# Performance work log

Measured on AMD Instinct MI355X. Metric: run time of the kernel, lower is better.

## Reference

```python
"""Two layers of a bidirectional hybrid encoder trunk with parallel head groups.

Each layer: RMSNorm -> one combined input projection whose columns are split
among three token-mixer head groups that all read the same normalised input:
  A) bidirectional gated linear attention (GLA, chunked, low-rank per-key decay)
  B) bidirectional HGRN2 gated linear recurrence with state expansion and a
     learned per-layer forget-gate lower bound that grows with depth
  C) multi-head latent attention (low-rank q / kv latents, decoupled rotary key)
The three group outputs are concatenated over head groups and mapped by one
output projection, then a residual add; then RMSNorm -> SwiGLU FFN -> residual.
A final RMSNorm closes the trunk.

Inputs:  x (BATCH, SEQ, D_MODEL) float32, positions (BATCH, SEQ) int32, weights.
Output:  (BATCH, SEQ, D_MODEL).
"""
import jax, jax.numpy as jnp
from jax import lax
import numpy as np

D_MODEL = 2048
BATCH = 2
SEQ = 16384
DEPTH = 2

GLA_HEADS = 4
GLA_DK = 64
GLA_DV = 128
GLA_GATE_RANK = 16
GLA_GATE_TEMP = 16.0
HGRN_HEADS = 4
HGRN_DK = 128
HGRN_DV = 128
MLA_HEADS = 8
MLA_Q_RANK = 512
MLA_KV_RANK = 512
MLA_NOPE = 128
MLA_ROPE = 64
MLA_DV = 128
ROPE_THETA = 10000.0
GLA_WIDTH = GLA_HEADS * GLA_DV
HGRN_WIDTH = HGRN_HEADS * HGRN_DV
MLA_WIDTH = MLA_HEADS * MLA_DV
MIX_WIDTH = GLA_WIDTH + HGRN_WIDTH + MLA_WIDTH
IN_SPLITS = (
    GLA_HEADS * GLA_DK,
    GLA_HEADS * GLA_DK,
    GLA_WIDTH,
    GLA_GATE_RANK,
    GLA_GATE_RANK,
    GLA_WIDTH,
    HGRN_HEADS * HGRN_DK,
    HGRN_HEADS * HGRN_DK,
    HGRN_HEADS * HGRN_DK,
    HGRN_WIDTH,
    HGRN_WIDTH,
    MLA_Q_RANK,
    MLA_KV_RANK,
    MLA_ROPE,
)
D_IN = sum(IN_SPLITS)
D_FF = ((8 * D_MODEL // 3 + 255) // 256) * 256
CHUNK = 64
Q_BLOCK = 128
EPS = 1e-6


def rmsnorm(x, g):
    xf = x.astype(jnp.float32)
    y = xf * lax.rsqrt(jnp.mean(xf * xf, axis=-1, keepdims=True) + EPS) * g.astype(jnp.float32)
    return y.astype(x.dtype)


def to_heads(a, n_heads):
    b, t, _ = a.shape
    return a.reshape(b, t, n_heads, -1).transpose(0, 2, 1, 3).astype(jnp.float32)


def chunk_gated_scan(q, k, v, log_g):
    """S_t = diag(exp(log_g_t)) S_{t-1} + k_t^T v_t ; o_t = q_t S_t, chunkwise.
    q, k, log_g: (B, H, T, dk); v: (B, H, T, dv); float32."""
    b, h, t, dk = q.shape
    dv = v.shape[-1]
    n = t // CHUNK

    def to_chunks(a):
        return a.reshape(b, h, n, CHUNK, a.shape[-1]).transpose(2, 0, 1, 3, 4)

    qc, kc, vc = to_chunks(q), to_chunks(k), to_chunks(v)
    gc = jnp.cumsum(to_chunks(log_g), axis=3)
    mask = jnp.tril(jnp.ones((CHUNK, CHUNK), dtype=bool))

    def step(state, inp):
        q_, k_, v_, g_ = inp
        diff = g_[:, :, :, None, :] - g_[:, :, None, :, :]
        decay = jnp.exp(jnp.where(mask[:, :, None], diff, -jnp.inf))
        att = jnp.einsum('bhid,bhjd,bhijd->bhij', q_, k_, decay)
        o = (jnp.einsum('bhij,bhjv->bhiv', att, v_)
             + jnp.einsum('bhid,bhdv->bhiv', q_ * jnp.exp(g_), state))
        g_last = g_[:, :, -1:, :]
        k_dec = k_ * jnp.exp(g_last - g_)
        state = (state * jnp.exp(g_last[:, :, 0, :])[..., None]
                 + jnp.einsum('bhjd,bhjv->bhdv', k_dec, v_))
        return state, o

    s0 = jnp.zeros((b, h, dk, dv), jnp.float32)
    _, o = lax.scan(step, s0, (qc, kc, vc, gc))
    return o.transpose(1, 2, 0, 3, 4).reshape(b, h, t, dv)


def bidir_gated(q, k_f, k_b, v, lg_f, lg_b):
    def flip(a):
        return jnp.flip(a, axis=2)
    o_f = chunk_gated_scan(q, k_f, v, lg_f)
    o_b = flip(chunk_gated_scan(flip(q), flip(k_b), flip(v), flip(lg_b)))
    return o_f + o_b


def gated_out_norm(o, u_g, gain, n_heads):
    b, h, t, dv = o.shape
    o = o.transpose(0, 2, 1, 3)
    g = u_g.astype(jnp.float32).reshape(b, t, h, dv)
    return (rmsnorm(o, gain) * jax.nn.silu(g)).reshape(b, t, h * dv)


def gla_mixer(u_q, u_k, u_v, u_af, u_ab, u_g, gate_up, gate_bias, out_norm):
    q = to_heads(u_q, GLA_HEADS) * (GLA_DK ** -0.5)
    k = to_heads(u_k, GLA_HEADS)
    v = to_heads(u_v, GLA_HEADS)

    def log_decay(u_a, d):
        z = u_a.astype(jnp.float32) @ gate_up[d].astype(jnp.float32) + gate_bias[d].astype(jnp.float32)
        return to_heads(jax.nn.log_sigmoid(z) / GLA_GATE_TEMP, GLA_HEADS)

    o = bidir_gated(q, k, k, v, log_decay(u_af, 0), log_decay(u_ab, 1))
    return gated_out_norm(o, u_g, out_norm, GLA_HEADS).astype(u_q.dtype)


def hgrn2_mixer(u_q, u_ff, u_fb, u_i, u_g, lower_bound, out_norm):
    q = to_heads(jax.nn.silu(u_q.astype(jnp.float32)), HGRN_HEADS)
    v = to_heads(u_i, HGRN_HEADS)

    def gates(u_f, lb):
        z = to_heads(u_f, HGRN_HEADS)
        lb = lb.reshape(1, HGRN_HEADS, 1, HGRN_DK)
        key = (1.0 - lb) * jax.nn.sigmoid(-z)
        log_f = jnp.logaddexp(jnp.log(lb), jnp.log1p(-lb) + jax.nn.log_sigmoid(z))
        return key, log_f

    k_f, lf_f = gates(u_ff, lower_bound[0])
    k_b, lf_b = gates(u_fb, lower_bound[1])
    o = bidir_gated(q, k_f, k_b, v, lf_f, lf_b)
    return gated_out_norm(o, u_g, out_norm, HGRN_HEADS).astype(u_q.dtype)


def rope(x, cos, sin):
    x1, x2 = jnp.split(x, 2, axis=-1)
    return jnp.concatenate([x1 * cos - x2 * sin, x2 * cos + x1 * sin], axis=-1)


def mla_mixer(u_cq, u_ckv, u_kr, cos, sin, qa_norm, w_qb, kva_norm, w_kvb):
    b, t, _ = u_cq.shape
    dqk = MLA_NOPE + MLA_ROPE
    q = (rmsnorm(u_cq, qa_norm) @ w_qb).reshape(b, t, MLA_HEADS, dqk)
    q_rope = rope(q[..., MLA_NOPE:], cos[:, :, None, :], sin[:, :, None, :])
    q = jnp.concatenate([q[..., :MLA_NOPE], q_rope], axis=-1)
    kv = (rmsnorm(u_ckv, kva_norm) @ w_kvb).reshape(b, t, MLA_HEADS, MLA_NOPE + MLA_DV)
    k_rope = rope(u_kr, cos, sin)
    k = jnp.concatenate(
        [kv[..., :MLA_NOPE], jnp.broadcast_to(k_rope[:, :, None, :], (b, t, MLA_HEADS, MLA_ROPE))], axis=-1)
    kh = k.transpose(0, 2, 1, 3)
    vh = kv[..., MLA_NOPE:].transpose(0, 2, 1, 3)
    scale = dqk ** -0.5
    nb = t // Q_BLOCK
    qb = q.reshape(b, nb, Q_BLOCK, MLA_HEADS, dqk).transpose(1, 0, 3, 2, 4)

    def attend(qi):
        s = jnp.einsum('bhqd,bhkd->bhqk', qi, kh).astype(jnp.float32) * scale
        p = jax.nn.softmax(s, axis=-1).astype(vh.dtype)
        return jnp.einsum('bhqk,bhkd->bhqd', p, vh)

    o = lax.map(attend, qb)
    return o.transpose(1, 0, 3, 2, 4).reshape(b, t, MLA_WIDTH)


def swiglu(h, w1, w3, w2):
    return (jax.nn.silu(h @ w1) * (h @ w3)) @ w2


def setup_inputs(seed: int = 0) -> dict:
    key = jax.random.key(seed)
    ks = jax.random.split(key, 20)
    f32 = jnp.float32

    def nrm(k, shape, fan_in):
        return jax.random.normal(k, shape, f32) * (fan_in ** -0.5)

    def gain(k, shape):
        return 1.0 + 0.02 * jax.random.normal(k, shape, f32)

    x = jax.random.normal(ks[0], (BATCH, SEQ, D_MODEL), f32)
    offsets = jax.random.randint(ks[1], (BATCH, 1), 0, 4096)
    positions = (jnp.arange(SEQ, dtype=jnp.int32)[None, :] + offsets).astype(jnp.int32)
    return {
        "x": x,
        "positions": positions,
        "w_in": nrm(ks[2], (DEPTH, D_MODEL, D_IN), D_MODEL),
        "gla_gate_up": nrm(ks[3], (DEPTH, 2, GLA_GATE_RANK, GLA_HEADS * GLA_DK), GLA_GATE_RANK),
        "gla_gate_bias": 0.1 * jax.random.normal(ks[4], (DEPTH, 2, GLA_HEADS * GLA_DK), f32),
        "gla_out_norm": gain(ks[5], (DEPTH, GLA_DV)),
        "hgrn_lb_logits": 0.5 * jax.random.normal(ks[6], (2, DEPTH, HGRN_HEADS * HGRN_DK), f32),
        "hgrn_out_norm": gain(ks[7], (DEPTH, HGRN_DV)),
        "mla_qa_norm": gain(ks[8], (DEPTH, MLA_Q_RANK)),
        "mla_w_qb": nrm(ks[9], (DEPTH, MLA_Q_RANK, MLA_HEADS * (MLA_NOPE + MLA_ROPE)), MLA_Q_RANK),
        "mla_kva_norm": gain(ks[10], (DEPTH, MLA_KV_RANK)),
        "mla_w_kvb": nrm(ks[11], (DEPTH, MLA_KV_RANK, MLA_HEADS * (MLA_NOPE + MLA_DV)), MLA_KV_RANK),
        "w_out": nrm(ks[12], (DEPTH, MIX_WIDTH, D_MODEL), MIX_WIDTH),
        "norm_mix": gain(ks[13], (DEPTH, D_MODEL)),
        "norm_ffn": gain(ks[14], (DEPTH, D_MODEL)),
        "ffn_w1": nrm(ks[15], (DEPTH, D_MODEL, D_FF), D_MODEL),
        "ffn_w3": nrm(ks[16], (DEPTH, D_MODEL, D_FF), D_MODEL),
        "ffn_w2": nrm(ks[17], (DEPTH, D_FF, D_MODEL), D_FF),
        "norm_final": gain(ks[18], (D_MODEL,)),
    }


def reference(x, positions, w_in, gla_gate_up, gla_gate_bias, gla_out_norm, hgrn_lb_logits,
              hgrn_out_norm, mla_qa_norm, mla_w_qb, mla_kva_norm, mla_w_kvb, w_out,
              norm_mix, norm_ffn, ffn_w1, ffn_w3, ffn_w2, norm_final):
    inv_freq = 1.0 / (ROPE_THETA ** (jnp.arange(0, MLA_ROPE, 2, dtype=jnp.float32) / MLA_ROPE))
    ang = positions.astype(jnp.float32)[..., None] * inv_freq
    cos = jnp.cos(ang).astype(x.dtype)
    sin = jnp.sin(ang).astype(x.dtype)
    lb_cum = jnp.cumsum(jax.nn.softmax(hgrn_lb_logits.astype(jnp.float32), axis=1), axis=1)
    lower_bounds = lb_cum - lb_cum[:, :1]
    split_idx = np.cumsum(IN_SPLITS)[:-1].tolist()

    h = x
    for l in range(DEPTH):
        u = rmsnorm(h, norm_mix[l]) @ w_in[l]
        (gq, gk, gv, gaf, gab, gg, hq, hff, hfb, hi, hg, cq, ckv, kr) = jnp.split(u, split_idx, axis=-1)
        y_gla = gla_mixer(gq, gk, gv, gaf, gab, gg, gla_gate_up[l], gla_gate_bias[l], gla_out_norm[l])
        y_hgrn = hgrn2_mixer(hq, hff, hfb, hi, hg, lower_bounds[:, l], hgrn_out_norm[l])
        y_mla = mla_mixer(cq, ckv, kr, cos, sin, mla_qa_norm[l], mla_w_qb[l], mla_kva_norm[l], mla_w_kvb[l])
        mixed = jnp.concatenate([y_gla, y_hgrn, y_mla.astype(h.dtype)], axis=-1)
        h = h + mixed @ w_out[l]
        h = h + swiglu(rmsnorm(h, norm_ffn[l]), ffn_w1[l], ffn_w3[l], ffn_w2[l])
    return rmsnorm(h, norm_final)
```

## Files before the change

### kernel.hip

```cpp
#include <hip/hip_runtime.h>
#include <hip/hip_cooperative_groups.h>
#include <cstdint>
#include <cstdio>
namespace cg = cooperative_groups;
#ifndef PH_ATT
#define PH_ATT 1
#endif
#ifndef PH_S1
#define PH_S1 1
#endif
#ifndef PH_S2
#define PH_S2 1
#endif
#ifndef PH_S3
#define PH_S3 1
#endif
#ifndef PH_GEMM
#define PH_GEMM 63
#endif
#ifndef PH_MISC
#define PH_MISC 1
#endif

#define LAS __attribute__((address_space(3)))
typedef unsigned short bf16_t;
typedef short bf16x8 __attribute__((ext_vector_type(8)));
typedef short s16x4 __attribute__((ext_vector_type(4)));
typedef float f32x2 __attribute__((ext_vector_type(2)));
typedef float f32x4 __attribute__((ext_vector_type(4)));
typedef float f32x16 __attribute__((ext_vector_type(16)));
typedef unsigned u32x2 __attribute__((ext_vector_type(2)));
typedef unsigned u32x4 __attribute__((ext_vector_type(4)));

constexpr int NB = 2, T = 16384, M = NB * T, DM = 2048, DIN = 5216, DINP = 5376, DFF = 5632, DEPTH = 2;
constexpr int C_GQ = 0, C_GK = 256, C_GV = 512, C_GAF = 1024, C_GAB = 1040, C_GG = 1056, C_HQ = 1568, C_HFF = 2080, C_HFB = 2592, C_HI = 3104, C_HG = 3616,
              C_CQ = 4128, C_CKV = 4640, C_KR = 5152;
constexpr float EPS = 1e-6f;
constexpr int NCH = T / 64;
constexpr size_t MiB = 1048576;
constexpr size_t WS_WIN = 0, WS_WQB = 21 * MiB, WS_WKVB = WS_WQB + 3 * MiB / 2, WS_WOUT = WS_WKVB + 2 * MiB, WS_W13 = WS_WOUT + 8 * MiB, WS_W2 = WS_W13 + 44 * MiB;
constexpr size_t WS_XN = 99 * MiB, WS_U = 227 * MiB, WS_Q = 563 * MiB, WS_KN = 659 * MiB, WS_V = 723 * MiB, WS_KR = 787 * MiB, WS_SG = 791 * MiB, WS_SH = 855 * MiB,
                 WS_DG = 983 * MiB, WS_DH = 984 * MiB, WS_COS = 986 * MiB, WS_SIN = 990 * MiB, WS_LB = 994 * MiB, WS_BAR = 995 * MiB, WS_END = 996 * MiB, WS_HID = WS_U;
static_assert(WS_W2 + 22 * MiB <= WS_XN, "weights");
constexpr int LDS_BYTES = 131072;

struct KArgs { const void* in[19]; float* out; unsigned char* ws; };

__device__ __forceinline__ float bf2f(unsigned v) { return __uint_as_float(v << 16); }
__device__ __forceinline__ unsigned f2bf(float f) { unsigned u = __float_as_uint(f); return (u + 0x7fffu + ((u >> 16) & 1u)) >> 16; }
__device__ __forceinline__ unsigned pk2(float lo, float hi) { return f2bf(lo) | (f2bf(hi) << 16); }
typedef __bf16 bf16x2_t __attribute__((ext_vector_type(2)));
__device__ __forceinline__ unsigned cvt_pk_bf16(float lo, float hi) { f32x2 v = {lo, hi}; bf16x2_t b = __builtin_convertvector(v, bf16x2_t); return __builtin_bit_cast(unsigned, b); }
__device__ __forceinline__ float wave_sum(float v) {
#pragma unroll
    for (int o = 1; o < 64; o <<= 1) v += __shfl_xor(v, o);
    return v;
}
__device__ __forceinline__ unsigned char* opq(unsigned char* q) { asm volatile("" : "+s"(q)); return q; }
__device__ __forceinline__ int opaque_tid() { int t = threadIdx.x; asm volatile("" : "+v"(t)); return t; }
#define DBGF(ws_, cond_, bit_) do { if (cond_) atomicOr((unsigned*)((ws_) + WS_BAR) + 32, (unsigned)(bit_)); } while (0)
__device__ __forceinline__ bool badf(float v) { return !(fabsf(v) < 1e30f); }
__device__ __forceinline__ float sigmoid_(float z) { return 1.f / (1.f + __expf(-z)); }
__device__ __forceinline__ float silu_(float z) { return z * sigmoid_(z); }
__device__ __forceinline__ float logsigmoid_(float z) { return fminf(z, 0.f) - log1pf(__expf(-fabsf(z))); }
__device__ __forceinline__ void unpack8(bf16x8 v, float* f) {
#pragma unroll
    for (int e = 0; e < 8; ++e) f[e] = bf2f((unsigned)(unsigned short)v[e]);
}
__device__ __forceinline__ bf16x8 pack8(const float* f) {
    u32x4 w = {cvt_pk_bf16(f[0], f[1]), cvt_pk_bf16(f[2], f[3]), cvt_pk_bf16(f[4], f[5]), cvt_pk_bf16(f[6], f[7])};
    return __builtin_bit_cast(bf16x8, w);
}

namespace pg8 {
#define PG8_LAS __attribute__((address_space(3)))
constexpr int BM = 256, BK = 64, HALF = 128, HTB = HALF * BK * 2, STAGE_BYTES = 8 * HTB, NXCD = 8, WGM = 8;
__host__ __device__ __forceinline__ int lds_byte(int r, int c) { const int st = (r >> 4) * 2 + (c >> 5), rr = r & 15, cc = c & 31, ob = rr * 64 + cc * 2; return st * 1024 + (ob ^ (((ob >> 9) & 1) << 5)); }
__host__ __device__ __forceinline__ void stage_rc(int b, int& R, int& C) { const int st = b / 1024, sb = b % 1024, swz = sb ^ (((sb >> 9) & 1) << 5); R = (st >> 1) * 16 + swz / 64; C = (st & 1) * 32 + (swz % 64) / 2; }
__host__ __device__ __forceinline__ int perm32(int rho) { const int n = rho >> 4, i = rho & 15; return 8 * (i >> 2) + 4 * n + (i & 3); }
struct Unit { int pm, pn; };
struct Gemm { const bf16_t* A; const bf16_t* Bt; int M, N, K, lda, ldb; };
struct StaticOrder {
    int nM, nN, nwg, G, c;
    __host__ __device__ void init(int M_, int N_, int G_, int c_) { nM = M_ / BM; nN = N_ / BM; nwg = nM * nN; G = G_; c = c_; }
    __host__ __device__ bool next(int i, Unit& u) const {
        const long L = (long)i * G + c; if (L >= nwg) return false;
        int wgid = (int)L; { const int q = nwg / NXCD, r = nwg % NXCD, xcd = wgid % NXCD, off = wgid / NXCD; wgid = (xcd < r ? xcd * (q + 1) : r * (q + 1) + (xcd - r) * q) + off; }
// ... 381 lines not shown
    } else {
        const int i = tid >> 3, d8 = tid & 7;
        const bf16_t* ur = u + (tok0 + i) * DINP;
        float ua[16]; unpack8(*(const bf16x8*)(ur + (dir ? C_GAB : C_GAF)), ua); unpack8(*(const bf16x8*)(ur + (dir ? C_GAB : C_GAF) + 8), ua + 8);
        const float* up = (const float*)a.in[3] + (size_t)((l * 2 + dir) * 16) * 256 + h * 64 + d8 * 8;
        const float* bs = (const float*)a.in[4] + (l * 2 + dir) * 256 + h * 64 + d8 * 8;
        f32x4 z0 = *(const f32x4*)bs, z1 = *(const f32x4*)(bs + 4);
#pragma unroll
        for (int r = 0; r < 16; ++r) { z0 += ua[r] * *(const f32x4*)(up + r * 256); z1 += ua[r] * *(const f32x4*)(up + r * 256 + 4); }
        f32x4 g0, g1;
#pragma unroll
        for (int e = 0; e < 4; ++e) { g0[e] = logsigmoid_(z0[e]) * (1.f / 16.f); g1[e] = logsigmoid_(z1[e]) * (1.f / 16.f); }
        *(LAS f32x4*)(G + i * C::LDG + d8 * 8) = g0; *(LAS f32x4*)(G + i * C::LDG + d8 * 8 + 4) = g1;
        *(LAS bf16x8*)(Kb + i * C::LDK_ + d8 * 8) = *(const bf16x8*)(ur + C_GK + h * 64 + d8 * 8);
    }
}
template <int TYPE>
__device__ __forceinline__ void cumsum_g(int dir, LAS unsigned char* lds, int tid) {
    using C = Cfg<TYPE>; constexpr int NSEG = 512 / C::DK, SEGL = 64 / NSEG;
    LAS float* G = (LAS float*)(lds + SC_G); LAS float* SG = (LAS float*)(lds + SC_SEG);
    const int d = tid % C::DK, seg = tid / C::DK;
    __syncthreads();
    float run = 0.f;
#pragma unroll
    for (int ii = 0; ii < SEGL; ++ii) { const int i = seg * SEGL + (dir ? SEGL - 1 - ii : ii); run += G[i * C::LDG + d]; G[i * C::LDG + d] = run; }
    SG[seg * 128 + d] = run;
    __syncthreads();
    float off = 0.f;
#pragma unroll
    for (int s = 0; s < NSEG; ++s) { const bool before = dir ? (s > seg) : (s < seg); if (before) off += SG[s * 128 + d]; }
#pragma unroll
    for (int ii = 0; ii < SEGL; ++ii) { const int i = seg * SEGL + ii; G[i * C::LDG + d] += off; }
    __syncthreads();
}
__device__ __forceinline__ void load_vT(const bf16_t* vsrc, LAS unsigned char* lds, int tid, unsigned char* wsd) {
    LAS bf16_t* VT = (LAS bf16_t*)(lds + SC_VT);
#pragma unroll
    for (int e2 = 0; e2 < 2; ++e2) { const int task = tid + 512 * e2, i = task & 63, v8 = task >> 6;
        const bf16x8 x = *(const bf16x8*)(vsrc + (size_t)i * DINP + v8 * 8);
#pragma unroll
        for (int e = 0; e < 8; ++e) { VT[(v8 * 8 + e) * LDT + i] = (bf16_t)x[e]; } }
}

template <int TYPE>
__device__ __forceinline__ void pass1_item(const KArgs& a, int l, int item, LAS unsigned char* lds) {
    unsigned char* const wsb = opq(a.ws);
    const int tid = opaque_tid();
    using C = Cfg<TYPE>; constexpr int DK = C::DK;
    const int c = item & (NCH - 1), dir = (item >> 8) & 1, h = (item >> 9) & 3, b = item >> 11;
    const size_t tok0 = (size_t)b * T + (size_t)c * 64;
    const bf16_t* u = (const bf16_t*)(wsb + WS_U);
    const int wid = tid >> 6, lane = tid & 63, fr = lane & 15, fq = lane >> 4;
    __syncthreads();
    load_lg_k<TYPE>(a, l, h, dir, tok0, lds, tid);
    load_vT(u + tok0 * DINP + (TYPE ? C_HI : C_GV) + h * 128, lds, tid, wsb);
    cumsum_g<TYPE>(dir, lds, tid);
    LAS float* G = (LAS float*)(lds + SC_G); LAS bf16_t* Kb = (LAS bf16_t*)(lds + SC_K); LAS bf16_t* KDT = (LAS bf16_t*)(lds + SC_KDT); LAS bf16_t* VT = (LAS bf16_t*)(lds + SC_VT);
    const int last = dir ? 0 : 63;
    float* Dout = (float*)(wsb + (TYPE ? WS_DH : WS_DG)) + (size_t)item * DK;
#pragma unroll
    for (int e2 = 0; e2 < DK / 64; ++e2) { const int task = tid + 512 * e2, i = task & 63, d8 = task >> 6;
        const f32x4 g0 = *(LAS f32x4*)(G + i * C::LDG + d8 * 8), g1 = *(LAS f32x4*)(G + i * C::LDG + d8 * 8 + 4);
        const f32x4 t0 = *(LAS f32x4*)(G + last * C::LDG + d8 * 8), t1 = *(LAS f32x4*)(G + last * C::LDG + d8 * 8 + 4);
        float kk[8]; unpack8(*(LAS bf16x8*)(Kb + i * C::LDK_ + d8 * 8), kk);
#pragma unroll
        for (int e = 0; e < 8; ++e) { const float gg = e < 4 ? g0[e] : g1[e - 4], tt = e < 4 ? t0[e] : t1[e - 4];
            KDT[(d8 * 8 + e) * LDT + i] = (bf16_t)f2bf(kk[e] * __expf(tt - gg)); }
        if (i == 0) { *(f32x4*)(Dout + d8 * 8) = (f32x4){__expf(t0[0]), __expf(t0[1]), __expf(t0[2]), __expf(t0[3])};
                      *(f32x4*)(Dout + d8 * 8 + 4) = (f32x4){__expf(t1[0]), __expf(t1[1]), __expf(t1[2]), __expf(t1[3])}; } }
    __syncthreads();
    bf16_t* ST = (bf16_t*)(wsb + (TYPE ? WS_SH : WS_SG)) + (size_t)item * 128 * DK;
    const bf16x8 b0 = *(LAS bf16x8*)(VT + (wid * 16 + fr) * LDT + fq * 8), b1 = *(LAS bf16x8*)(VT + (wid * 16 + fr) * LDT + 32 + fq * 8);
#pragma unroll
    for (int dt = 0; dt < DK / 16; ++dt) {
        const bf16x8 a0 = *(LAS bf16x8*)(KDT + (dt * 16 + fr) * LDT + fq * 8), a1 = *(LAS bf16x8*)(KDT + (dt * 16 + fr) * LDT + 32 + fq * 8);
        f32x4 acc = {0.f, 0.f, 0.f, 0.f};
        acc = __builtin_amdgcn_mfma_f32_16x16x32_bf16(a0, b0, acc, 0, 0, 0);
        acc = __builtin_amdgcn_mfma_f32_16x16x32_bf16(a1, b1, acc, 0, 0, 0);
        u32x2 w; w.x = cvt_pk_bf16(acc[0], acc[1]); w.y = cvt_pk_bf16(acc[2], acc[3]);
        *(u32x2*)(ST + (size_t)(wid * 16 + fr) * DK + dt * 16 + fq * 4) = w;
    }
}

template <int TYPE>
__device__ __forceinline__ void pass2_task(const KArgs& a, int task) {
    unsigned char* const wsb = opq(a.ws);
    constexpr int DK = Cfg<TYPE>::DK, PPI = 128 * DK / 2;
    const int chain = task / PPI, e = task % PPI, dir = chain & 1, d = (2 * e) % DK;
    unsigned* ST = (unsigned*)(wsb + (TYPE ? WS_SH : WS_SG)) + (size_t)chain * NCH * PPI + e;
    const float* Dp = (const float*)(wsb + (TYPE ? WS_DH : WS_DG)) + (size_t)chain * NCH * DK + d;
    float s0 = 0.f, s1 = 0.f;
    for (int sb = 0; sb < NCH; sb += 8) {
        unsigned uv[8]; f32x2 dv[8];
#pragma unroll
        for (int k = 0; k < 8; ++k) { const int ci = dir ? NCH - 1 - (sb + k) : sb + k; uv[k] = ST[(size_t)ci * PPI]; dv[k] = *(const f32x2*)(Dp + (size_t)ci * DK); }
#pragma unroll
        for (int k = 0; k < 8; ++k) { const int ci = dir ? NCH - 1 - (sb + k) : sb + k;
            ST[(size_t)ci * PPI] = pk2(s0, s1);
            s0 = dv[k][0] * s0 + bf2f(uv[k] & 0xffffu); s1 = dv[k][1] * s1 + bf2f(uv[k] >> 16); }
    }
}

template <int TYPE>
__device__ __forceinline__ void pass3_item(const KArgs& a, int l, int item, LAS unsigned char* lds) {
    unsigned char* const wsb = opq(a.ws);
    const int tid = opaque_tid();
    using C = Cfg<TYPE>; constexpr int DK = C::DK;
    const int c = item & (NCH - 1), h = (item >> 8) & 3, b = item >> 10;
    const size_t tok0 = (size_t)b * T + (size_t)c * 64;
    const bf16_t* u = (const bf16_t*)(wsb + WS_U);
    const int wid = tid >> 6, lane = tid & 63, fr = lane & 15, fq = lane >> 4;
    LAS float* G = (LAS float*)(lds + SC_G); LAS bf16_t* Kb = (LAS bf16_t*)(lds + SC_K); LAS bf16_t* QT = (LAS bf16_t*)(lds + SC_QT); LAS bf16_t* QG = (LAS bf16_t*)(lds + SC_QG);
    LAS bf16_t* VT = (LAS bf16_t*)(lds + SC_VT); LAS bf16_t* P = (LAS bf16_t*)(lds + SC_P); LAS float* RSQ = (LAS float*)(lds + SC_RSQ);
    __syncthreads();
    load_vT(u + tok0 * DINP + (TYPE ? C_HI : C_GV) + h * 128, lds, tid, wsb);
    f32x4 o[4];
#pragma unroll
    for (int it = 0; it < 4; ++it) o[it] = (f32x4){0.f, 0.f, 0.f, 0.f};
#pragma unroll 1
    for (int dir = 0; dir < 2; ++dir) {
        const int sitem = ((b * 4 + h) * 2 + dir) * NCH + c;
        const bf16_t* ST = (const bf16_t*)(wsb + (TYPE ? WS_SH : WS_SG)) + (size_t)sitem * 128 * DK + (size_t)(wid * 16 + fr) * DK + fq * 8;
        bf16x8 sf[DK / 32];
#pragma unroll
        for (int ks = 0; ks < DK / 32; ++ks) sf[ks] = *(const bf16x8*)(ST + ks * 32);
        if (dir) __syncthreads();
        load_lg_k<TYPE>(a, l, h, dir, tok0, lds, tid);
        cumsum_g<TYPE>(dir, lds, tid);
#pragma unroll
        for (int e2 = 0; e2 < DK / 64; ++e2) { const int task = tid + 512 * e2, i = task / C::ND8, d8 = task % C::ND8;
            const f32x4 g0 = *(LAS f32x4*)(G + i * C::LDG + d8 * 8), g1 = *(LAS f32x4*)(G + i * C::LDG + d8 * 8 + 4);
            const f32x4 m0 = *(LAS f32x4*)(G + 32 * C::LDG + d8 * 8), m1 = *(LAS f32x4*)(G + 32 * C::LDG + d8 * 8 + 4);
            float kk[8], qq[8], qt[8], qg[8]; unpack8(*(LAS bf16x8*)(Kb + i * C::LDK_ + d8 * 8), kk);
            unpack8(*(const bf16x8*)(u + (tok0 + i) * DINP + (TYPE ? C_HQ + h * 128 : C_GQ + h * 64) + d8 * 8), qq);
#pragma unroll
            for (int e = 0; e < 8; ++e) { const float gg = e < 4 ? g0[e] : g1[e - 4], gm = e < 4 ? m0[e] : m1[e - 4];
                const float q = TYPE ? silu_(qq[e]) : qq[e] * 0.125f;
                qt[e] = q * __expf(gg - gm); qg[e] = q * __expf(gg); kk[e] = kk[e] * __expf(gm - gg); }
            *(LAS bf16x8*)(QT + i * C::LDK_ + d8 * 8) = pack8(qt); *(LAS bf16x8*)(QG + i * C::LDK_ + d8 * 8) = pack8(qg); *(LAS bf16x8*)(Kb + i * C::LDK_ + d8 * 8) = pack8(kk); }
        __syncthreads();
        { const int it = wid >> 1;
#pragma unroll
          for (int jj = 0; jj < 2; ++jj) { const int jt = 2 * (wid & 1) + jj;
            f32x4 acc = {0.f, 0.f, 0.f, 0.f};
#pragma unroll
            for (int ks = 0; ks < DK / 32; ++ks) {
                const bf16x8 af = *(LAS bf16x8*)(QT + (it * 16 + fr) * C::LDK_ + ks * 32 + fq * 8), bfr = *(LAS bf16x8*)(Kb + (jt * 16 + fr) * C::LDK_ + ks * 32 + fq * 8);
                acc = __builtin_amdgcn_mfma_f32_16x16x32_bf16(af, bfr, acc, 0, 0, 0); }
#pragma unroll
            for (int r = 0; r < 4; ++r) { const int i = it * 16 + fq * 4 + r, j = jt * 16 + fr; const bool keep = dir ? (j >= i) : (j <= i);
                P[i * LDT + j] = (bf16_t)f2bf(keep ? acc[r] : 0.f); } } }
        __syncthreads();
        const bf16x8 vb0 = *(LAS bf16x8*)(VT + (wid * 16 + fr) * LDT + fq * 8), vb1 = *(LAS bf16x8*)(VT + (wid * 16 + fr) * LDT + 32 + fq * 8);
#pragma unroll
        for (int it = 0; it < 4; ++it) {
            const bf16x8 p0 = *(LAS bf16x8*)(P + (it * 16 + fr) * LDT + fq * 8), p1 = *(LAS bf16x8*)(P + (it * 16 + fr) * LDT + 32 + fq * 8);
            o[it] = __builtin_amdgcn_mfma_f32_16x16x32_bf16(p0, vb0, o[it], 0, 0, 0);
            o[it] = __builtin_amdgcn_mfma_f32_16x16x32_bf16(p1, vb1, o[it], 0, 0, 0);
#pragma unroll
            for (int ks = 0; ks < DK / 32; ++ks) { const bf16x8 af = *(LAS bf16x8*)(QG + (it * 16 + fr) * C::LDK_ + ks * 32 + fq * 8);
                o[it] = __builtin_amdgcn_mfma_f32_16x16x32_bf16(af, sf[ks], o[it], 0, 0, 0); }
        }
    }
#pragma unroll
    for (int it = 0; it < 4; ++it)
#pragma unroll
        for (int r = 0; r < 4; ++r) { float s = o[it][r] * o[it][r]; s += __shfl_xor(s, 1); s += __shfl_xor(s, 2); s += __shfl_xor(s, 4); s += __shfl_xor(s, 8);
            if (fr == 0) RSQ[wid * 64 + it * 16 + fq * 4 + r] = s; }
    __syncthreads();
    const float gain = ((const float*)a.in[TYPE ? 7 : 5])[l * 128 + wid * 16 + fr];
    bf16_t* mix = (bf16_t*)(wsb + WS_XN);
#pragma unroll
    for (int it = 0; it < 4; ++it)
#pragma unroll
        for (int r = 0; r < 4; ++r) { const int i = it * 16 + fq * 4 + r; float s = 0.f;
#pragma unroll
            for (int w = 0; w < 8; ++w) s += RSQ[w * 64 + i];
            const float rstd = rsqrtf(s * (1.f / 128.f) + EPS);
            const float gt = bf2f(u[(tok0 + i) * DINP + (TYPE ? C_HG : C_GG) + h * 128 + wid * 16 + fr]);
            const float yv = o[it][r] * rstd * gain * silu_(gt);
            mix[(tok0 + i) * DM + (TYPE ? 512 : 0) + h * 128 + wid * 16 + fr] = (bf16_t)f2bf(yv); }
}
}
__device__ __forceinline__ void rmsnorm_rows_bf16(const float* src, const float* gain, bf16_t* dst) {
    const int tid = opaque_tid(), lane = tid & 63, gw = blockIdx.x * 8 + (tid >> 6), ngw = gridDim.x * 8;
    for (int m = gw; m < M; m += ngw) {
        const f32x4* xr = (const f32x4*)(src + (size_t)m * DM) + lane;
        f32x4 v[8]; float s = 0.f;
#pragma unroll
        for (int j = 0; j < 8; ++j) { v[j] = xr[64 * j]; s += (v[j][0] * v[j][0] + v[j][1] * v[j][1]) + (v[j][2] * v[j][2] + v[j][3] * v[j][3]); }
        const float rstd = rsqrtf(wave_sum(s) * (1.f / DM) + EPS);
        u32x2* o8 = (u32x2*)(dst + (size_t)m * DM) + lane;
#pragma unroll
        for (int j = 0; j < 8; ++j) { const f32x4 g = ((const f32x4*)gain)[lane + 64 * j];
            u32x2 w; w.x = cvt_pk_bf16(v[j][0] * rstd * g[0], v[j][1] * rstd * g[1]); w.y = cvt_pk_bf16(v[j][2] * rstd * g[2], v[j][3] * rstd * g[3]); o8[64 * j] = w; }
    }
}
__device__ __forceinline__ void rmsnorm_rows_f32_inplace(float* buf, const float* gain) {
    const int tid = opaque_tid(), lane = tid & 63, gw = blockIdx.x * 8 + (tid >> 6), ngw = gridDim.x * 8;
    for (int m = gw; m < M; m += ngw) {
        f32x4* xr = (f32x4*)(buf + (size_t)m * DM) + lane;
        f32x4 v[8]; float s = 0.f;
#pragma unroll
        for (int j = 0; j < 8; ++j) { v[j] = xr[64 * j]; s += (v[j][0] * v[j][0] + v[j][1] * v[j][1]) + (v[j][2] * v[j][2] + v[j][3] * v[j][3]); }
        const float rstd = rsqrtf(wave_sum(s) * (1.f / DM) + EPS);
#pragma unroll
        for (int j = 0; j < 8; ++j) { const f32x4 g = ((const f32x4*)gain)[lane + 64 * j]; xr[64 * j] = v[j] * rstd * g; }
    }
}
__device__ __forceinline__ void convert_weights(const KArgs& a, int l, LAS unsigned char* lds) {
    unsigned char* const wsb = opq(a.ws);
    const int tid = opaque_tid();
    LAS float* tile = (LAS float*)lds;
    constexpr int I_IN = 32 * 84, I_QB = 8 * 24, I_KVB = 8 * 32, I_OUT = 32 * 32, I_13 = 32 * 176, I_2 = 88 * 32, NIT = I_IN + I_QB + I_KVB + I_OUT + I_13 + I_2;
    for (int it = blockIdx.x; it < NIT; it += gridDim.x) {
        int r = it, mode = 0, N, K, nkt; const float* w0; const float* w1 = nullptr; bf16_t* WT;
        if (r < I_IN) { w0 = (const float*)a.in[2] + (size_t)l * DM * DIN; N = DIN; K = DM; nkt = 32; WT = (bf16_t*)(wsb + WS_WIN); }
        else if ((r -= I_IN) < I_QB) { w0 = (const float*)a.in[9] + (size_t)l * 512 * 1536; N = 1536; K = 512; nkt = 8; mode = 1; WT = (bf16_t*)(wsb + WS_WQB); }
        else if ((r -= I_QB) < I_KVB) { w0 = (const float*)a.in[11] + (size_t)l * 512 * 2048; N = 2048; K = 512; nkt = 8; WT = (bf16_t*)(wsb + WS_WKVB); }
        else if ((r -= I_KVB) < I_OUT) { w0 = (const float*)a.in[12] + (size_t)l * DM * DM; N = DM; K = DM; nkt = 32; WT = (bf16_t*)(wsb + WS_WOUT); }
        else if ((r -= I_OUT) < I_13) { w0 = (const float*)a.in[15] + (size_t)l * DM * DFF; w1 = (const float*)a.in[16] + (size_t)l * DM * DFF; N = DFF; K = DM; nkt = 32; mode = 2; WT = (bf16_t*)(wsb + WS_W13); }
        else { r -= I_13; w0 = (const float*)a.in[17] + (size_t)l * DFF * DM; N = DM; K = DFF; nkt = 88; WT = (bf16_t*)(wsb + WS_W2); }
        const int kt = r % nkt, rt = r / nkt, r0 = rt * 64, k0 = kt * 64;
        __syncthreads();
#pragma unroll
        for (int e = 0; e < 8; ++e) { const int idx = tid + 512 * e, rl = idx & 63, kl = idx >> 6, rr = r0 + rl, k = k0 + kl; float v;
            if (mode == 0) v = rr < N ? w0[(size_t)k * N + rr] : 0.f;
            else if (mode == 1) { const int hh = rr / 192, ee = rr % 192; const int col = ee < 128 ? hh * 192 + ee : hh * 192 + 128 + ((ee - 128) & 1) * 32 + ((ee - 128) >> 1); v = w0[(size_t)k * N + col]; }
            else { const int g = rr >> 5, n = (rr >> 4) & 1, i = rr & 15; v = (n ? w1 : w0)[(size_t)k * N + 16 * g + i]; }
            tile[kl * 65 + rl] = v; }
        __syncthreads();
#pragma unroll
        for (int e = 0; e < 4; ++e) { const int idx = tid + 512 * e, kp = idx & 31, rl = idx >> 5;
            *(unsigned*)(WT + (size_t)(r0 + rl) * K + k0 + 2 * kp) = pk2(tile[(2 * kp) * 65 + rl], tile[(2 * kp + 1) * 65 + rl]); }
    }
    __syncthreads();
}
__device__ __forceinline__ void tables_phase(const KArgs& a) {
    unsigned char* const wsb = opq(a.ws);
    const int tid = opaque_tid();
    const int* pos = (const int*)a.in[1];
    float* cs = (float*)(wsb + WS_COS); float* sn = (float*)(wsb + WS_SIN);
    const int gt = blockIdx.x * 512 + tid, ngt = gridDim.x * 512;
    for (int idx = gt; idx < M * 32; idx += ngt) { const int tok = idx >> 5, i = idx & 31;
        const float inv = 1.0f / exp2f((float)(2 * i) * (1.f / 64.f) * 13.287712379549449f);
        const float ang = (float)pos[tok] * inv;
        double rev = (double)ang * 0.15915494309189535; rev -= rint(rev);
        const float f = (float)rev;
        cs[idx] = __builtin_amdgcn_cosf(f); sn[idx] = __builtin_amdgcn_sinf(f); }
    if (blockIdx.x == 0) { const float* lg = (const float*)a.in[6]; float* lb = (float*)(wsb + WS_LB);
        for (int p = tid; p < 2 * 512; p += 512) { const int dir = p >> 9, c = p & 511;
            float mx = -1e30f;
#pragma unroll
            for (int l = 0; l < DEPTH; ++l) mx = fmaxf(mx, lg[(dir * DEPTH + l) * 512 + c]);
            float den = 0.f;
#pragma unroll
            for (int l = 0; l < DEPTH; ++l) den += __expf(lg[(dir * DEPTH + l) * 512 + c] - mx);
            float cum = 0.f;
#pragma unroll
            for (int l = 0; l < DEPTH; ++l) { if (l > 0) cum += __expf(lg[(dir * DEPTH + l) * 512 + c] - mx) / den; lb[(dir * DEPTH + l) * 512 + c] = cum; } } }
}
__device__ __forceinline__ void mla_prep(const KArgs& a, int l) {
    unsigned char* const wsb = opq(a.ws);
    const int tid = opaque_tid(), lane = tid & 63, gw = blockIdx.x * 8 + (tid >> 6), ngw = gridDim.x * 8;
    bf16_t* u = (bf16_t*)(wsb + WS_U); bf16_t* kr = (bf16_t*)(wsb + WS_KR);
    const float* cs = (const float*)(wsb + WS_COS); const float* sn = (const float*)(wsb + WS_SIN);
    const float* gq = (const float*)a.in[8] + l * 512 + lane * 8; const float* gkv = (const float*)a.in[10] + l * 512 + lane * 8;
    for (int tok = gw; tok < M; tok += ngw) {
        bf16_t* ur = u + (size_t)tok * DINP;
#pragma unroll
        for (int w = 0; w < 2; ++w) { bf16_t* p = ur + (w ? C_CKV : C_CQ) + lane * 8; const float* g = w ? gkv : gq;
            float f[8]; unpack8(*(const bf16x8*)p, f); float s = 0.f;
#pragma unroll
            for (int e = 0; e < 8; ++e) s += f[e] * f[e];
            const float rstd = rsqrtf(wave_sum(s) * (1.f / 512.f) + EPS);
#pragma unroll
            for (int e = 0; e < 8; ++e) f[e] = f[e] * rstd * g[e];
            *(bf16x8*)p = pack8(f); }
        if (lane < 32) { const float x1 = bf2f(ur[C_KR + lane]), x2 = bf2f(ur[C_KR + 32 + lane]), c = cs[(size_t)tok * 32 + lane], s = sn[(size_t)tok * 32 + lane];
            *(unsigned*)(kr + (size_t)tok * 64 + 2 * lane) = pk2(x1 * c - x2 * s, x2 * c + x1 * s); }
    }
}

__device__ __forceinline__ void grid_barrier(unsigned* bar, unsigned nblk, unsigned& epoch) {
    __builtin_amdgcn_fence(__ATOMIC_RELEASE, "agent");
    asm volatile("s_waitcnt vmcnt(0) lgkmcnt(0)" ::: "memory");
    __syncthreads();
    epoch += nblk;
    if (threadIdx.x == 0) {
        __hip_atomic_fetch_add(bar, 1u, __ATOMIC_RELEASE, __HIP_MEMORY_SCOPE_AGENT);
        while (__hip_atomic_load(bar, __ATOMIC_ACQUIRE, __HIP_MEMORY_SCOPE_AGENT) < epoch) __builtin_amdgcn_s_sleep(2);
    }
    __syncthreads();
    __builtin_amdgcn_fence(__ATOMIC_ACQUIRE, "agent");
}
__global__ void __launch_bounds__(512, 2) mega_fwd(KArgs a) {
    extern __shared__ __attribute__((aligned(16))) unsigned char smem[];
    cg::grid_group grid = cg::this_grid();
    LAS unsigned char* lds = (LAS unsigned char*)smem;
    const int G = gridDim.x, bx = blockIdx.x;
    const float* x = (const float*)a.in[0];
    unsigned epoch = 0; unsigned* const gbar = (unsigned*)(a.ws + WS_BAR);
#define GBAR() grid_barrier(gbar, (unsigned)G, epoch)

#if PH_MISC
    tables_phase(a);
    convert_weights(a, 0, lds);
#endif
    rmsnorm_rows_bf16(x, (const float*)a.in[13], (bf16_t*)(opq(a.ws) + WS_XN));
    grid.sync();
    GBAR();
#pragma unroll 1
    for (int l = 0; l < DEPTH; ++l) {
        if (l > 0) {
#if PH_MISC
            convert_weights(a, l, lds);
#endif
            rmsnorm_rows_bf16(a.out, (const float*)a.in[13] + l * DM, (bf16_t*)(opq(a.ws) + WS_XN));
            GBAR();
        }
        { pg8::Gemm g{(const bf16_t*)(opq(a.ws) + WS_XN), (const bf16_t*)(opq(a.ws) + WS_WIN), M, DINP, DM, DM, DM}; pg8::StaticOrder S; S.init(M, DINP, G, bx);
          pg8::EpiU E{(bf16_t*)(opq(a.ws) + WS_U), DINP};
          __syncthreads(); if (PH_GEMM & 1) pg8::gemm_phase<pg8::EpiU, pg8::StaticOrder, true, true>(lds, g, S, E); }
        GBAR();
#if PH_MISC
        mla_prep(a, l);
#endif
#if PH_S1
        for (int it = bx; it < 4096; it += G) scan::pass1_item<1>(a, l, it, lds);
        for (int it = bx; it < 4096; it += G) scan::pass1_item<0>(a, l, it, lds);
#endif
        GBAR();
#if PH_S2
        for (int t = bx * 512 + opaque_tid(); t < 131072; t += G * 512) scan::pass2_task<1>(a, t);
        for (int t = bx * 512 + opaque_tid(); t < 65536; t += G * 512) scan::pass2_task<0>(a, t);
#endif
        { pg8::Gemm g{(const bf16_t*)(opq(a.ws) + WS_U) + C_CQ, (const bf16_t*)(opq(a.ws) + WS_WQB), M, 1536, 512, DINP, 512}; pg8::StaticOrder S; S.init(M, 1536, G, bx);
          pg8::EpiQ E{(bf16_t*)(opq(a.ws) + WS_Q), (const float*)(opq(a.ws) + WS_COS), (const float*)(opq(a.ws) + WS_SIN)};
          __syncthreads(); if (PH_GEMM & 2) pg8::gemm_phase<pg8::EpiQ, pg8::StaticOrder, true, true>(lds, g, S, E); }
        { pg8::Gemm g{(const bf16_t*)(opq(a.ws) + WS_U) + C_CKV, (const bf16_t*)(opq(a.ws) + WS_WKVB), M, 2048, 512, DINP, 512}; pg8::StaticOrder S; S.init(M, 2048, G, bx);
          pg8::EpiKV E{(bf16_t*)(opq(a.ws) + WS_KN), (bf16_t*)(opq(a.ws) + WS_V)};
          __syncthreads(); if (PH_GEMM & 4) pg8::gemm_phase<pg8::EpiKV, pg8::StaticOrder, true, true>(lds, g, S, E); }
        GBAR();
        { const bool x8 = (G % 8) == 0; const int xcd = bx & 7, slot = bx >> 3, nslot = G >> 3;
          for (int pr = 0; pr < (x8 ? 2 : 16); ++pr) { const int p = x8 ? xcd + 8 * pr : pr, b = p >> 3, h = p & 7;
            for (int qb = x8 ? slot : bx; qb < 64; qb += x8 ? nslot : G) {
              const bf16_t* Qb = (const bf16_t*)(opq(a.ws) + WS_Q) + ((size_t)(b * 8 + h) * T + (size_t)qb * 256) * 192;
              const bf16_t* Kn = (const bf16_t*)(opq(a.ws) + WS_KN) + (size_t)(b * 8 + h) * T * 128;
              const bf16_t* Kr = (const bf16_t*)(opq(a.ws) + WS_KR) + (size_t)b * T * 64;
              const bf16_t* Vh = (const bf16_t*)(opq(a.ws) + WS_V) + (size_t)(b * 8 + h) * T * 128;
              bf16_t* Ob = (bf16_t*)(opq(a.ws) + WS_XN) + ((size_t)b * T + (size_t)qb * 256) * DM + 1024 + h * 128;
#if PH_ATT
              att::attn_unit(Qb, Kn, Kr, Vh, Ob, (char*)smem);
#else
              { const int t_ = opaque_tid(); bf16_t* zp = Ob + (size_t)(t_ >> 1) * DM + (t_ & 1) * 64; (void)Qb; (void)Kn; (void)Kr; (void)Vh;
                for (int z_ = 0; z_ < 8; ++z_) *(u32x4*)(zp + z_ * 8) = (u32x4){0u, 0u, 0u, 0u}; }
#endif
 } } }
#if PH_S3
        for (int it = bx; it < 2048; it += G) scan::pass3_item<1>(a, l, it, lds);
        for (int it = bx; it < 2048; it += G) scan::pass3_item<0>(a, l, it, lds);
#else
        { bf16_t* mz = (bf16_t*)(opq(a.ws) + WS_XN); for (size_t z_ = (size_t)bx * 512 + opaque_tid(); z_ < (size_t)M * 128; z_ += (size_t)G * 512) *(u32x4*)(mz + (z_ >> 7) * DM + (z_ & 127) * 8) = (u32x4){0u, 0u, 0u, 0u}; }
#endif
        GBAR();
        { pg8::Gemm g{(const bf16_t*)(opq(a.ws) + WS_XN), (const bf16_t*)(opq(a.ws) + WS_WOUT), M, DM, DM, DM, DM}; pg8::StaticOrder S; S.init(M, DM, G, bx);
          pg8::EpiRes E{l == 0 ? x : (const float*)a.out, a.out};
          __syncthreads(); if (PH_GEMM & 8) pg8::gemm_phase<pg8::EpiRes, pg8::StaticOrder, true, true>(lds, g, S, E); }
        GBAR();
        rmsnorm_rows_bf16(a.out, (const float*)a.in[14] + l * DM, (bf16_t*)(opq(a.ws) + WS_XN));
        GBAR();
        { pg8::Gemm g{(const bf16_t*)(opq(a.ws) + WS_XN), (const bf16_t*)(opq(a.ws) + WS_W13), M, 2 * DFF, DM, DM, DM}; pg8::StaticOrder S; S.init(M, 2 * DFF, G, bx);
          pg8::EpiSwi E{(bf16_t*)(opq(a.ws) + WS_HID)};
          __syncthreads(); if (PH_GEMM & 16) pg8::gemm_phase<pg8::EpiSwi, pg8::StaticOrder, true, true>(lds, g, S, E); }
        GBAR();
        { pg8::Gemm g{(const bf16_t*)(opq(a.ws) + WS_HID), (const bf16_t*)(opq(a.ws) + WS_W2), M, DM, DFF, DFF, DFF}; pg8::StaticOrder S; S.init(M, DM, G, bx);
          pg8::EpiRes E{(const float*)a.out, a.out};
          __syncthreads(); if (PH_GEMM & 32) pg8::gemm_phase<pg8::EpiRes, pg8::StaticOrder, true, true>(lds, g, S, E); }
        GBAR();
    }
    rmsnorm_rows_f32_inplace(a.out, (const float*)a.in[18]);
}

extern "C" void kernel_launch(void* const* d_in, const int* in_sizes, int n_in, void* d_out, int out_size, void* d_ws, size_t ws_size, hipStream_t stream) {
    static int grid = 0;
    if (grid == 0) {
        if (n_in != 19 || out_size != M * DM || ws_size < WS_END) { fprintf(stderr, "kernel_launch: unexpected shapes (n_in %d out %d ws %zu)\n", n_in, out_size, ws_size); grid = -1; return; }
        int dev = 0, cus = 0, per_cu = 0;
        hipGetDevice(&dev); hipDeviceGetAttribute(&cus, hipDeviceAttributeMultiprocessorCount, dev);
        if (hipFuncSetAttribute((const void*)mega_fwd, hipFuncAttributeMaxDynamicSharedMemorySize, LDS_BYTES) != hipSuccess) { fprintf(stderr, "kernel_launch: hipFuncSetAttribute failed\n"); grid = -1; return; }
        if (hipOccupancyMaxActiveBlocksPerMultiprocessor(&per_cu, (const void*)mega_fwd, 512, LDS_BYTES) != hipSuccess || per_cu < 1) { fprintf(stderr, "kernel_launch: occupancy query says %d\n", per_cu); per_cu = 1; }
        (void)hipGetLastError();
        grid = cus * (per_cu > 1 ? 1 : per_cu);
    }
    if (grid < 0) return;
    KArgs a{};
    for (int i = 0; i < 19; ++i) a.in[i] = d_in[i];
    a.out = (float*)d_out; a.ws = (unsigned char*)d_ws;
    if (hipMemsetAsync((char*)d_ws + WS_BAR, 0, 256, stream) != hipSuccess) { fprintf(stderr, "kernel_launch: memset failed\n"); return; }
    void* args[] = {&a};
    hipError_t e = hipLaunchCooperativeKernel((const void*)mega_fwd, dim3(grid), dim3(512), args, LDS_BYTES, stream);
    if (e != hipSuccess) fprintf(stderr, "kernel_launch: cooperative launch failed: %s (grid %d)\n", hipGetErrorString(e), grid);
}
```

Baseline: 16.18 ms.

## Merge scan pass2 chains into one triple task and vectorise weight conversion

Pass 2 of the chunked scans now gives each thread three independent chains: two HGRN halves and one GLA element. They are processed at bf16 element granularity with double-buffered prefetch, replacing two separate loops over packed pairs. This is meant to raise memory-level parallelism and fill the single launch, at the cost of scattered 16-bit stores. Weight conversion now uses float4 global loads and 16-byte packed stores for most modes to cut memory transactions. The change also adds compile-time probe macros that repeat phases for timing; they are off by default.

```diff
diff --git a/kernel.hip b/kernel.hip
--- a/kernel.hip
+++ b/kernel.hip
@@ -3,6 +3,18 @@
 #include <cstdint>
 #include <cstdio>
 namespace cg = cooperative_groups;
+#ifndef PROBE_GEMM_REP
+#define PROBE_GEMM_REP 1
+#endif
+#ifndef PROBE_SCAN_REP
+#define PROBE_SCAN_REP 1
+#endif
+#ifndef PROBE_CVT_REP
+#define PROBE_CVT_REP 1
+#endif
+#ifndef PROBE_ATT_REP
+#define PROBE_ATT_REP 1
+#endif
 #ifndef PH_ATT
 #define PH_ATT 1
 #endif
@@ -550,23 +562,41 @@
     }
 }
 
-template <int TYPE>
-__device__ __forceinline__ void pass2_task(const KArgs& a, int task) {
+struct P2Chain { bf16_t* st; const float* dp; size_t sstride; int dstride; int dir; };
+__device__ __forceinline__ P2Chain p2_chain(unsigned char* wsb, int type, int E) {
+    const int DK = type ? 128 : 64, IPI = 128 * DK;
+    const int chain = E / IPI, e = E % IPI;
+    P2Chain c; c.st = (bf16_t*)(wsb + (type ? WS_SH : WS_SG)) + (size_t)chain * NCH * IPI + e;
+    c.dp = (const float*)(wsb + (type ? WS_DH : WS_DG)) + (size_t)chain * NCH * DK + (e % DK);
+    c.sstride = (size_t)IPI; c.dstride = DK; c.dir = chain & 1; return c;
+}
+__device__ __forceinline__ void pass2_triple(const KArgs& a, int t) {
     unsigned char* const wsb = opq(a.ws);
-    constexpr int DK = Cfg<TYPE>::DK, PPI = 128 * DK / 2;
-    const int chain = task / PPI, e = task % PPI, dir = chain & 1, d = (2 * e) % DK;
-    unsigned* ST = (unsigned*)(wsb + (TYPE ? WS_SH : WS_SG)) + (size_t)chain * NCH * PPI + e;
-    const float* Dp = (const float*)(wsb + (TYPE ? WS_DH : WS_DG)) + (size_t)chain * NCH * DK + d;
-    float s0 = 0.f, s1 = 0.f;
+    const P2Chain c0 = p2_chain(wsb, 1, t), c1 = p2_chain(wsb, 1, t + 131072), c2 = p2_chain(wsb, 0, t);
+    float s0 = 0.f, s1 = 0.f, s2 = 0.f;
+    unsigned short uA[3][4], uB[3][4]; float dA[3][4], dB[3][4];
+#define P2_CI(c, s) ((c).dir ? NCH - 1 - (s) : (s))
+#define P2_LOAD(U, D, sb) do { _Pragma("unroll") for (int k = 0; k < 4; ++k) { \
+        const int i0_ = P2_CI(c0, (sb) + k), i1_ = P2_CI(c1, (sb) + k), i2_ = P2_CI(c2, (sb) + k); \
+        U[0][k] = c0.st[(size_t)i0_ * c0.sstride]; D[0][k] = c0.dp[(size_t)i0_ * c0.dstride]; \
+        U[1][k] = c1.st[(size_t)i1_ * c1.sstride]; D[1][k] = c1.dp[(size_t)i1_ * c1.dstride]; \
+        U[2][k] = c2.st[(size_t)i2_ * c2.sstride]; D[2][k] = c2.dp[(size_t)i2_ * c2.dstride]; } } while (0)
+#define P2_STEP(U, D, sb) do { _Pragma("unroll") for (int k = 0; k < 4; ++k) { \
+        const int i0_ = P2_CI(c0, (sb) + k), i1_ = P2_CI(c1, (sb) + k), i2_ = P2_CI(c2, (sb) + k); \
+        c0.st[(size_t)i0_ * c0.sstride] = (bf16_t)f2bf(s0); s0 = D[0][k] * s0 + bf2f(U[0][k]); \
+        c1.st[(size_t)i1_ * c1.sstride] = (bf16_t)f2bf(s1); s1 = D[1][k] * s1 + bf2f(U[1][k]); \
+        c2.st[(size_t)i2_ * c2.sstride] = (bf16_t)f2bf(s2); s2 = D[2][k] * s2 + bf2f(U[2][k]); } } while (0)
+    P2_LOAD(uA, dA, 0);
+#pragma unroll 1
     for (int sb = 0; sb < NCH; sb += 8) {
-        unsigned uv[8]; f32x2 dv[8];
-#pragma unroll
-        for (int k = 0; k < 8; ++k) { const int ci = dir ? NCH - 1 - (sb + k) : sb + k; uv[k] = ST[(size_t)ci * PPI]; dv[k] = *(const f32x2*)(Dp + (size_t)ci * DK); }
-#pragma unroll
-        for (int k = 0; k < 8; ++k) { const int ci = dir ? NCH - 1 - (sb + k) : sb + k;
-            ST[(size_t)ci * PPI] = pk2(s0, s1);
-            s0 = dv[k][0] * s0 + bf2f(uv[k] & 0xffffu); s1 = dv[k][1] * s1 + bf2f(uv[k] >> 16); }
-    }
+        P2_LOAD(uB, dB, sb + 4);
+        P2_STEP(uA, dA, sb);
+        if (sb + 8 < NCH) P2_LOAD(uA, dA, sb + 8);
+        P2_STEP(uB, dB, sb + 4);
+    }
+#undef P2_CI
+#undef P2_LOAD
+#undef P2_STEP
 }
 
 template <int TYPE>
@@ -691,16 +721,24 @@
         else { r -= I_13; w0 = (const float*)a.in[17] + (size_t)l * DFF * DM; N = DM; K = DFF; nkt = 88; WT = (bf16_t*)(wsb + WS_W2); }
         const int kt = r % nkt, rt = r / nkt, r0 = rt * 64, k0 = kt * 64;
         __syncthreads();
-#pragma unroll
-        for (int e = 0; e < 8; ++e) { const int idx = tid + 512 * e, rl = idx & 63, kl = idx >> 6, rr = r0 + rl, k = k0 + kl; float v;
-            if (mode == 0) v = rr < N ? w0[(size_t)k * N + rr] : 0.f;
-            else if (mode == 1) { const int hh = rr / 192, ee = rr % 192; const int col = ee < 128 ? hh * 192 + ee : hh * 192 + 128 + ((ee - 128) & 1) * 32 + ((ee - 128) >> 1); v = w0[(size_t)k * N + col]; }
-            else { const int g = rr >> 5, n = (rr >> 4) & 1, i = rr & 15; v = (n ? w1 : w0)[(size_t)k * N + 16 * g + i]; }
-            tile[kl * 65 + rl] = v; }
+        if (mode == 1) {
+#pragma unroll
+            for (int e = 0; e < 8; ++e) { const int idx = tid + 512 * e, rl = idx & 63, kl = idx >> 6, rr = r0 + rl, k = k0 + kl;
+                const int hh = rr / 192, ee = rr % 192; const int col = ee < 128 ? hh * 192 + ee : hh * 192 + 128 + ((ee - 128) & 1) * 32 + ((ee - 128) >> 1);
+                tile[kl * 65 + rl] = w0[(size_t)k * N + col]; }
+        } else {
+#pragma unroll
+            for (int e = 0; e < 2; ++e) { const int idx = tid + 512 * e, r4 = (idx & 15) * 4, kl = idx >> 4, rr = r0 + r4, k = k0 + kl;
+                f32x4 v = {0.f, 0.f, 0.f, 0.f};
+                if (mode == 0) { if (rr < N) v = *(const f32x4*)(w0 + (size_t)k * N + rr); }
+                else { const int g = rr >> 5, n = (rr >> 4) & 1, i = rr & 15; v = *(const f32x4*)((n ? w1 : w0) + (size_t)k * N + 16 * g + i); }
+                tile[kl * 65 + r4] = v[0]; tile[kl * 65 + r4 + 1] = v[1]; tile[kl * 65 + r4 + 2] = v[2]; tile[kl * 65 + r4 + 3] = v[3]; }
+        }
         __syncthreads();
-#pragma unroll
-        for (int e = 0; e < 4; ++e) { const int idx = tid + 512 * e, kp = idx & 31, rl = idx >> 5;
-            *(unsigned*)(WT + (size_t)(r0 + rl) * K + k0 + 2 * kp) = pk2(tile[(2 * kp) * 65 + rl], tile[(2 * kp + 1) * 65 + rl]); }
+        { const int k8 = tid & 7, rl = tid >> 3;
+          u32x4 w; w.x = pk2(tile[(8 * k8 + 0) * 65 + rl], tile[(8 * k8 + 1) * 65 + rl]); w.y = pk2(tile[(8 * k8 + 2) * 65 + rl], tile[(8 * k8 + 3) * 65 + rl]);
+          w.z = pk2(tile[(8 * k8 + 4) * 65 + rl], tile[(8 * k8 + 5) * 65 + rl]); w.w = pk2(tile[(8 * k8 + 6) * 65 + rl], tile[(8 * k8 + 7) * 65 + rl]);
+          *(u32x4*)(WT + (size_t)(r0 + rl) * K + k0 + 8 * k8) = w; }
     }
     __syncthreads();
 }
@@ -774,6 +812,9 @@
 #if PH_MISC
     tables_phase(a);
     convert_weights(a, 0, lds);
+#if PROBE_CVT_REP > 1
+    convert_weights(a, 0, lds);
+#endif
 #endif
     rmsnorm_rows_bf16(x, (const float*)a.in[13], (bf16_t*)(opq(a.ws) + WS_XN));
     grid.sync();
@@ -783,13 +824,20 @@
         if (l > 0) {
 #if PH_MISC
             convert_weights(a, l, lds);
+#if PROBE_CVT_REP > 1
+            convert_weights(a, l, lds);
+#endif
 #endif
             rmsnorm_rows_bf16(a.out, (const float*)a.in[13] + l * DM, (bf16_t*)(opq(a.ws) + WS_XN));
             GBAR();
         }
         { pg8::Gemm g{(const bf16_t*)(opq(a.ws) + WS_XN), (const bf16_t*)(opq(a.ws) + WS_WIN), M, DINP, DM, DM, DM}; pg8::StaticOrder S; S.init(M, DINP, G, bx);
           pg8::EpiU E{(bf16_t*)(opq(a.ws) + WS_U), DINP};
-          __syncthreads(); if (PH_GEMM & 1) pg8::gemm_phase<pg8::EpiU, pg8::StaticOrder, true, true>(lds, g, S, E); }
+          __syncthreads(); if (PH_GEMM & 1) pg8::gemm_phase<pg8::EpiU, pg8::StaticOrder, true, true>(lds, g, S, E);
+#if PROBE_GEMM_REP > 1
+          __syncthreads(); if (PH_GEMM & 1) pg8::gemm_phase<pg8::EpiU, pg8::StaticOrder, true, true>(lds, g, S, E);
+#endif
+ }
         GBAR();
 #if PH_MISC
         mla_prep(a, l);
@@ -797,18 +845,29 @@
 #if PH_S1
         for (int it = bx; it < 4096; it += G) scan::pass1_item<1>(a, l, it, lds);
         for (int it = bx; it < 4096; it += G) scan::pass1_item<0>(a, l, it, lds);
+#if PROBE_SCAN_REP > 1
+        for (int it = bx; it < 4096; it += G) scan::pass1_item<1>(a, l, it, lds);
+        for (int it = bx; it < 4096; it += G) scan::pass1_item<0>(a, l, it, lds);
+#endif
 #endif
         GBAR();
 #if PH_S2
-        for (int t = bx * 512 + opaque_tid(); t < 131072; t += G * 512) scan::pass2_task<1>(a, t);
-        for (int t = bx * 512 + opaque_tid(); t < 65536; t += G * 512) scan::pass2_task<0>(a, t);
+        for (int t = bx * 512 + opaque_tid(); t < 131072; t += G * 512) scan::pass2_triple(a, t);
 #endif
         { pg8::Gemm g{(const bf16_t*)(opq(a.ws) + WS_U) + C_CQ, (const bf16_t*)(opq(a.ws) + WS_WQB), M, 1536, 512, DINP, 512}; pg8::StaticOrder S; S.init(M, 1536, G, bx);
           pg8::EpiQ E{(bf16_t*)(opq(a.ws) + WS_Q), (const float*)(opq(a.ws) + WS_COS), (const float*)(opq(a.ws) + WS_SIN)};
-          __syncthreads(); if (PH_GEMM & 2) pg8::gemm_phase<pg8::EpiQ, pg8::StaticOrder, true, true>(lds, g, S, E); }
+          __syncthreads(); if (PH_GEMM & 2) pg8::gemm_phase<pg8::EpiQ, pg8::StaticOrder, true, true>(lds, g, S, E);
+#if PROBE_GEMM_REP > 1
+          __syncthreads(); if (PH_GEMM & 2) pg8::gemm_phase<pg8::EpiQ, pg8::StaticOrder, true, true>(lds, g, S, E);
+#endif
+ }
         { pg8::Gemm g{(const bf16_t*)(opq(a.ws) + WS_U) + C_CKV, (const bf16_t*)(opq(a.ws) + WS_WKVB), M, 2048, 512, DINP, 512}; pg8::StaticOrder S; S.init(M, 2048, G, bx);
           pg8::EpiKV E{(bf16_t*)(opq(a.ws) + WS_KN), (bf16_t*)(opq(a.ws) + WS_V)};
-          __syncthreads(); if (PH_GEMM & 4) pg8::gemm_phase<pg8::EpiKV, pg8::StaticOrder, true, true>(lds, g, S, E); }
+          __syncthreads(); if (PH_GEMM & 4) pg8::gemm_phase<pg8::EpiKV, pg8::StaticOrder, true, true>(lds, g, S, E);
+#if PROBE_GEMM_REP > 1
+          __syncthreads(); if (PH_GEMM & 4) pg8::gemm_phase<pg8::EpiKV, pg8::StaticOrder, true, true>(lds, g, S, E);
+#endif
+ }
         GBAR();
         { const bool x8 = (G % 8) == 0; const int xcd = bx & 7, slot = bx >> 3, nslot = G >> 3;
           for (int pr = 0; pr < (x8 ? 2 : 16); ++pr) { const int p = x8 ? xcd + 8 * pr : pr, b = p >> 3, h = p & 7;
@@ -819,7 +878,7 @@
               const bf16_t* Vh = (const bf16_t*)(opq(a.ws) + WS_V) + (size_t)(b * 8 + h) * T * 128;
               bf16_t* Ob = (bf16_t*)(opq(a.ws) + WS_XN) + ((size_t)b * T + (size_t)qb * 256) * DM + 1024 + h * 128;
 #if PH_ATT
-              att::attn_unit(Qb, Kn, Kr, Vh, Ob, (char*)smem);
+              for (int rep_ = 0; rep_ < PROBE_ATT_REP; ++rep_) att::attn_unit(Qb, Kn, Kr, Vh, Ob, (char*)smem);
 #else
               { const int t_ = opaque_tid(); bf16_t* zp = Ob + (size_t)(t_ >> 1) * DM + (t_ & 1) * 64; (void)Qb; (void)Kn; (void)Kr; (void)Vh;
                 for (int z_ = 0; z_ < 8; ++z_) *(u32x4*)(zp + z_ * 8) = (u32x4){0u, 0u, 0u, 0u}; }
@@ -828,6 +887,10 @@
 #if PH_S3
         for (int it = bx; it < 2048; it += G) scan::pass3_item<1>(a, l, it, lds);
         for (int it = bx; it < 2048; it += G) scan::pass3_item<0>(a, l, it, lds);
+#if PROBE_SCAN_REP > 1
+        for (int it = bx; it < 2048; it += G) scan::pass3_item<1>(a, l, it, lds);
+        for (int it = bx; it < 2048; it += G) scan::pass3_item<0>(a, l, it, lds);
+#endif
 #else
         { bf16_t* mz = (bf16_t*)(opq(a.ws) + WS_XN); for (size_t z_ = (size_t)bx * 512 + opaque_tid(); z_ < (size_t)M * 128; z_ += (size_t)G * 512) *(u32x4*)(mz + (z_ >> 7) * DM + (z_ & 127) * 8) = (u32x4){0u, 0u, 0u, 0u}; }
 #endif
@@ -840,7 +903,11 @@
         GBAR();
         { pg8::Gemm g{(const bf16_t*)(opq(a.ws) + WS_XN), (const bf16_t*)(opq(a.ws) + WS_W13), M, 2 * DFF, DM, DM, DM}; pg8::StaticOrder S; S.init(M, 2 * DFF, G, bx);
           pg8::EpiSwi E{(bf16_t*)(opq(a.ws) + WS_HID)};
-          __syncthreads(); if (PH_GEMM & 16) pg8::gemm_phase<pg8::EpiSwi, pg8::StaticOrder, true, true>(lds, g, S, E); }
+          __syncthreads(); if (PH_GEMM & 16) pg8::gemm_phase<pg8::EpiSwi, pg8::StaticOrder, true, true>(lds, g, S, E);
+#if PROBE_GEMM_REP > 1
+          __syncthreads(); if (PH_GEMM & 16) pg8::gemm_phase<pg8::EpiSwi, pg8::StaticOrder, true, true>(lds, g, S, E);
+#endif
+ }
         GBAR();
         { pg8::Gemm g{(const bf16_t*)(opq(a.ws) + WS_HID), (const bf16_t*)(opq(a.ws) + WS_W2), M, DM, DFF, DFF, DFF}; pg8::StaticOrder S; S.init(M, DM, G, bx);
           pg8::EpiRes E{(const float*)a.out, a.out};
```

Result: no change. 15.90 ms (-1.7%).
